# Performance work log

Hardware: AMD Instinct MI355X
Metric: run time of the kernel (lower is better)

The kernel has to match this reference:

```python
"""One inference step (DEPTH=2 layers) of a hybrid causal decoder trunk, run for a prompt group and a sample group with shared weights.

Layer i uses token mixer (i mod 2): layer 0 = multi-scale causal pooling mixer (PoolFormer style), layer 1 = multi-scale retention (RetNet, chunkwise-recurrent form). Every layer: x += mixer(rmsnorm(x)); x += convffn(rmsnorm(x)); x += sigmoid(rmsnorm(x) @ Wg) * (p[i] @ Wp). Final RMSNorm.

Inputs:
  x_prompt (BATCH, SEQ, D_MODEL), x_sample (DEC_BATCH, DEC_SEQ, D_MODEL)
  p_prompt (DEPTH, BATCH, SEQ, PLE_DIM), p_sample (DEPTH, DEC_BATCH, DEC_SEQ, PLE_DIM)
  state_pool (N_POOL_LAYERS, DEC_BATCH, POOL_BUF, D_MODEL): last 15 normalised mixer-input rows
  state_ret (N_RET_LAYERS, DEC_BATCH, RET_HEADS, RET_DK, RET_DV): retention recurrent state
  state_conv (DEPTH, DEC_BATCH, CONV_W-1, 2*FFN_DIM): last 2 up-projected ConvFFN rows
Output tuple:
  (y_prompt (BATCH, SEQ, D_MODEL), y_sample (DEC_BATCH, DEC_SEQ, D_MODEL),
   new_pool_prompt (N_POOL_LAYERS, BATCH, POOL_BUF, D_MODEL), new_pool_sample (N_POOL_LAYERS, DEC_BATCH, POOL_BUF, D_MODEL),
   new_ret_prompt (N_RET_LAYERS, BATCH, RET_HEADS, RET_DK, RET_DV), new_ret_sample (N_RET_LAYERS, DEC_BATCH, RET_HEADS, RET_DK, RET_DV),
   new_conv_prompt (DEPTH, BATCH, CONV_W-1, 2*FFN_DIM), new_conv_sample (DEPTH, DEC_BATCH, CONV_W-1, 2*FFN_DIM))
"""
import jax, jax.numpy as jnp
from jax import lax

D_MODEL = 2048
BATCH = 4
SEQ = 2048
DEPTH = 2
DEC_BATCH = 128
DEC_SEQ = 4
PAST_LEN = 16384

N_MIXERS = 2
N_POOL_LAYERS = (DEPTH + 1) // 2
N_RET_LAYERS = DEPTH // 2
POOL_WINDOWS = (2, 4, 8, 16)
POOL_GROUPS = len(POOL_WINDOWS)
POOL_GW = D_MODEL // POOL_GROUPS
POOL_BUF = max(POOL_WINDOWS) - 1
RET_HEADS = 8
RET_DK = D_MODEL // RET_HEADS
RET_DV = 2 * RET_DK
RET_QK = RET_HEADS * RET_DK
RET_V = RET_HEADS * RET_DV
RET_CHUNK = 128
ROPE_BASE = 10000.0
FFN_DIM = 5632
CONV_W = 3
PLE_DIM = 256
EPS = 1e-6


F32 = jnp.float32


def _rmsnorm(x, g):
    xf = x.astype(F32)
    y = xf * lax.rsqrt(jnp.mean(xf * xf, axis=-1, keepdims=True) + EPS)
    return (y * g.astype(F32)).astype(x.dtype)


def _pool_mixer(h, buf, pos0, w, scale):
    B, T, D = h.shape
    h_ext = jnp.concatenate([buf.astype(h.dtype), h], axis=1)
    cs = jnp.cumsum(h_ext.astype(F32), axis=1)
    cs = jnp.concatenate([jnp.zeros((B, 1, D), F32), cs], axis=1)
    pos = pos0 + jnp.arange(T)
    P = POOL_BUF
    outs = []
    for gi, win in enumerate(POOL_WINDOWS):
        sl = slice(gi * POOL_GW, (gi + 1) * POOL_GW)
        hi = cs[:, P + 1:P + 1 + T, sl]
        lo = cs[:, P + 1 - win:P + 1 - win + T, sl]
        cnt = jnp.minimum(pos + 1, win).astype(F32)[None, :, None]
        d = (hi - lo) / cnt - h[..., sl].astype(F32)
        outs.append(jnp.einsum('btc,cd->btd', d.astype(h.dtype), w[gi]))
    y = jnp.concatenate(outs, axis=-1) * scale
    return y, h_ext[:, -P:]


def _rotary(x, pos):
    half = RET_DK // 2
    inv = ROPE_BASE ** (-jnp.arange(half, dtype=F32) / half)
    ang = pos.astype(F32)[:, None] * inv[None, :]
    cos, sin = jnp.cos(ang), jnp.sin(ang)
    x1, x2 = x[..., :half], x[..., half:]
    return jnp.concatenate([x1 * cos - x2 * sin, x1 * sin + x2 * cos], axis=-1)


def _retention_decays(C):
    log_g = jnp.log1p(-(2.0 ** (-5.0 - jnp.arange(RET_HEADS, dtype=F32))))
    n = jnp.arange(C, dtype=F32)
    diff = n[:, None] - n[None, :]
    intra = jnp.where(diff >= 0, jnp.exp(log_g[:, None, None] * jnp.maximum(diff, 0.0)), 0.0)
    cross = jnp.exp(log_g[:, None] * (n + 1.0))
    kdec = jnp.exp(log_g[:, None] * (C - 1.0 - n))
    sdec = jnp.exp(log_g * C)
    return intra, cross, kdec, sdec


def _retention(h, s0, pos0, w_in, w_out):
    B, T, _ = h.shape
    proj = jnp.einsum('btd,de->bte', h, w_in)
    q = proj[..., :RET_QK]
    k = proj[..., RET_QK:2 * RET_QK]
    v = proj[..., 2 * RET_QK:2 * RET_QK + RET_V]
    g = proj[..., 2 * RET_QK + RET_V:]

    def heads(t, dh):
        return t.reshape(B, T, RET_HEADS, dh).transpose(0, 2, 1, 3).astype(F32)

    pos = pos0 + jnp.arange(T)
    q = _rotary(heads(q, RET_DK), pos)
    k = _rotary(heads(k, RET_DK), pos) * (RET_DK ** -0.5)
    v = heads(v, RET_DV)
    C = RET_CHUNK if T % RET_CHUNK == 0 else T
    nc = T // C
    intra, cross, kdec, sdec = _retention_decays(C)

    def to_chunks(t):
        return jnp.moveaxis(t.reshape(B, RET_HEADS, nc, C, t.shape[-1]), 2, 0)

    def step(S, qkv):
        qc, kc, vc = qkv
        sc = jnp.einsum('bhnk,bhmk->bhnm', qc, kc) * intra
        o = (jnp.einsum('bhnm,bhmv->bhnv', sc, vc)
             + jnp.einsum('bhnk,bhkv->bhnv', qc, S) * cross[None, :, :, None])
        S = sdec[None, :, None, None] * S + jnp.einsum('bhmk,bhmv->bhkv', kc * kdec[None, :, :, None], vc)
        return S, o

    s_new, o = lax.scan(step, s0.astype(F32), (to_chunks(q), to_chunks(k), to_chunks(v)))
    o = jnp.moveaxis(o, 0, 2).reshape(B, RET_HEADS, T, RET_DV)
    mu = jnp.mean(o, axis=-1, keepdims=True)
    var = jnp.mean(jnp.square(o - mu), axis=-1, keepdims=True)
    o = (o - mu) * lax.rsqrt(var + EPS)
    o = o.transpose(0, 2, 1, 3).reshape(B, T, RET_V)
    y = jnp.einsum('btv,vd->btd', (jax.nn.silu(g.astype(F32)) * o).astype(h.dtype), w_out)
    return y, s_new


def _conv_ffn(h, buf, w_up, cw, cb, w_down):
    T = h.shape[1]
    u = jnp.einsum('btd,df->btf', h, w_up)
    u_ext = jnp.concatenate([buf.astype(u.dtype), u], axis=1)
    c = cw[0] * u_ext[:, :T] + cw[1] * u_ext[:, 1:T + 1] + cw[2] * u_ext[:, 2:T + 2] + cb
    gate, up = c[..., :FFN_DIM], c[..., FFN_DIM:]
    y = jnp.einsum('btf,fd->btd', jax.nn.silu(gate) * up, w_down)
    return y, u_ext[:, -(CONV_W - 1):]


def _trunk(x, p, pool_bufs, ret_states, conv_bufs, pos0, norm_mix, norm_ffn, norm_ple, norm_final,
           pool_w, pool_scale, ret_w_in, ret_w_out, ffn_w_up, ffn_conv_w, ffn_conv_b, ffn_w_down,
           ple_w_proj, ple_w_gate):
    new_pool, new_ret, new_conv = [], [], []
    for i in range(DEPTH):
        h = _rmsnorm(x, norm_mix[i])
        j = i // N_MIXERS
        if i % N_MIXERS == 0:
            y, nb = _pool_mixer(h, pool_bufs[j], pos0, pool_w[j], pool_scale[j])
            new_pool.append(nb)
        else:
            y, ns = _retention(h, ret_states[j], pos0, ret_w_in[j], ret_w_out[j])
            new_ret.append(ns)
        x = x + y
        h = _rmsnorm(x, norm_ffn[i])
        y, nc = _conv_ffn(h, conv_bufs[i], ffn_w_up[i], ffn_conv_w[i], ffn_conv_b[i], ffn_w_down[i])
        new_conv.append(nc)
        x = x + y
        gate = jax.nn.sigmoid(jnp.einsum('btd,de->bte', _rmsnorm(x, norm_ple[i]), ple_w_gate[i]).astype(F32))
        emb = jnp.einsum('btp,pd->btd', p[i].astype(x.dtype), ple_w_proj[i])
        x = x + (gate * emb.astype(F32)).astype(x.dtype)
    return _rmsnorm(x, norm_final), jnp.stack(new_pool), jnp.stack(new_ret), jnp.stack(new_conv)


def setup_inputs(seed: int = 0) -> dict:
    key = jax.random.key(seed)
    ks = jax.random.split(key, 24)
    nrm = jax.random.normal
    F2 = 2 * FFN_DIM
    return {
        "x_prompt": nrm(ks[0], (BATCH, SEQ, D_MODEL), F32),
        "x_sample": nrm(ks[1], (DEC_BATCH, DEC_SEQ, D_MODEL), F32),
        "p_prompt": nrm(ks[2], (DEPTH, BATCH, SEQ, PLE_DIM), F32),
        "p_sample": nrm(ks[3], (DEPTH, DEC_BATCH, DEC_SEQ, PLE_DIM), F32),
        "state_pool": nrm(ks[4], (N_POOL_LAYERS, DEC_BATCH, POOL_BUF, D_MODEL), F32),
        "state_ret": 0.1 * nrm(ks[5], (N_RET_LAYERS, DEC_BATCH, RET_HEADS, RET_DK, RET_DV), F32),
        "state_conv": nrm(ks[6], (DEPTH, DEC_BATCH, CONV_W - 1, F2), F32),
        "norm_mix": 1.0 + 0.02 * nrm(ks[7], (DEPTH, D_MODEL), F32),
        "norm_ffn": 1.0 + 0.02 * nrm(ks[8], (DEPTH, D_MODEL), F32),
        "norm_ple": 1.0 + 0.02 * nrm(ks[9], (DEPTH, D_MODEL), F32),
        "norm_final": 1.0 + 0.02 * nrm(ks[10], (D_MODEL,), F32),
        "pool_w": nrm(ks[11], (N_POOL_LAYERS, POOL_GROUPS, POOL_GW, POOL_GW), F32) * POOL_GW ** -0.5,
        "pool_scale": 0.5 + 0.05 * nrm(ks[12], (N_POOL_LAYERS, D_MODEL), F32),
        "ret_w_in": nrm(ks[13], (N_RET_LAYERS, D_MODEL, 2 * RET_QK + 2 * RET_V), F32) * D_MODEL ** -0.5,
        "ret_w_out": nrm(ks[14], (N_RET_LAYERS, RET_V, D_MODEL), F32) * RET_V ** -0.5,
        "ffn_w_up": nrm(ks[15], (DEPTH, D_MODEL, F2), F32) * D_MODEL ** -0.5,
        "ffn_conv_w": 0.5 * nrm(ks[16], (DEPTH, CONV_W, F2), F32),
        "ffn_conv_b": 0.01 * nrm(ks[17], (DEPTH, F2), F32),
        "ffn_w_down": nrm(ks[18], (DEPTH, FFN_DIM, D_MODEL), F32) * FFN_DIM ** -0.5,
        "ple_w_proj": nrm(ks[19], (DEPTH, PLE_DIM, D_MODEL), F32) * PLE_DIM ** -0.5,
        "ple_w_gate": nrm(ks[20], (DEPTH, D_MODEL, D_MODEL), F32) * D_MODEL ** -0.5,
    }


def reference(x_prompt, x_sample, p_prompt, p_sample, state_pool, state_ret, state_conv,
              norm_mix, norm_ffn, norm_ple, norm_final, pool_w, pool_scale, ret_w_in, ret_w_out,
              ffn_w_up, ffn_conv_w, ffn_conv_b, ffn_w_down, ple_w_proj, ple_w_gate):
    dt = x_prompt.dtype
    zero_pool = jnp.zeros((N_POOL_LAYERS, BATCH, POOL_BUF, D_MODEL), dt)
    zero_ret = jnp.zeros((N_RET_LAYERS, BATCH, RET_HEADS, RET_DK, RET_DV), F32)
    zero_conv = jnp.zeros((DEPTH, BATCH, CONV_W - 1, 2 * FFN_DIM), dt)
    y_prompt, pool_p, ret_p, conv_p = _trunk(
        x_prompt, p_prompt, zero_pool, zero_ret, zero_conv, 0,
        norm_mix, norm_ffn, norm_ple, norm_final, pool_w, pool_scale, ret_w_in, ret_w_out,
        ffn_w_up, ffn_conv_w, ffn_conv_b, ffn_w_down, ple_w_proj, ple_w_gate)
    y_sample, pool_s, ret_s, conv_s = _trunk(
        x_sample, p_sample, state_pool, state_ret, state_conv, PAST_LEN,
        norm_mix, norm_ffn, norm_ple, norm_final, pool_w, pool_scale, ret_w_in, ret_w_out,
        ffn_w_up, ffn_conv_w, ffn_conv_b, ffn_w_down, ple_w_proj, ple_w_gate)
    return (y_prompt, y_sample, pool_p, pool_s, ret_p, ret_s, conv_p, conv_s)
```

## Files before the change

kernel.hip:

```cpp
#include <hip/hip_runtime.h>
#include <cstdio>
#include <cstdint>

#ifndef MK_ONE_LAUNCH
#define MK_ONE_LAUNCH 1
#endif

#ifndef PROBE_DUP
#define PROBE_DUP 0
#endif
#define REP(k) _Pragma("unroll") for (int rep_ = 0; rep_ < 1 + ((PROBE_DUP >> (k)) & 1); ++rep_)
#define LAS __attribute__((address_space(3)))
#define GAS __attribute__((address_space(1)))
typedef unsigned short bf16;
typedef short bf16x8 __attribute__((ext_vector_type(8)));
typedef short s16x4 __attribute__((ext_vector_type(4)));
typedef float f32x4 __attribute__((ext_vector_type(4)));
typedef float f32x2 __attribute__((ext_vector_type(2)));
typedef unsigned u32x4 __attribute__((ext_vector_type(4)));
typedef unsigned u32x2 __attribute__((ext_vector_type(2)));
typedef GAS unsigned gu32;

constexpr int D = 2048, NB = 4, SEQ = 2048, DB = 128, DS = 4;
constexpr int MP = NB * SEQ, MS = DB * DS, M = MP + MS;
// ... 35 lines not shown
              WS_XSA + (size_t)M * D * 4 <= WS_XSB && WS_XSB + (size_t)M * D * 4 <= WS_XB0 && WS_XB0 + (size_t)M * D * 2 <= WS_XB1 && WS_XB1 + (size_t)M * D * 2 <= WS_U &&
              WS_U + (size_t)M * F2 * 2 <= WS_ACT && WS_ACT + (size_t)M * FF * 2 <= WS_PROJ && WS_PROJ + (size_t)M * NPROJ * 2 <= WS_OB && WS_OB + (size_t)M * 4096 * 2 <= WS_END, "ws activations");
static_assert(WS_ROPE + (size_t)2 * NPOS * 128 * 4 <= WS_WPOOL && WS_SSQV + 7 * SSQV_STRIDE <= CTL_ZERO_BYTES && (size_t)M * 4 <= SSQV_STRIDE, "ws tables");
constexpr int CW_BAR = 4096, CW_PCNT = 8192;

constexpr int RING_BYTES = 131072, XA_BYTES = 4096, LDSCTL_OFF = RING_BYTES + XA_BYTES, MISC_OFF = LDSCTL_OFF + 320, XCH_OFF = LDSCTL_OFF + 1024, XCH_BYTES = 8192, LDS_BYTES = 147456;

__device__ __forceinline__ unsigned f2bf(float f) { unsigned u = __builtin_bit_cast(unsigned, f); return (u + 0x7fffu + ((u >> 16) & 1u)) >> 16; }
__device__ __forceinline__ unsigned pk2(float lo, float hi) { unsigned r; asm("v_cvt_pk_bf16_f32 %0, %1, %2" : "=v"(r) : "v"(lo), "v"(hi)); return r; }
__device__ __forceinline__ float bflo(unsigned w) { return __builtin_bit_cast(float, w << 16); }
__device__ __forceinline__ float bfhi(unsigned w) { return __builtin_bit_cast(float, w & 0xffff0000u); }
__device__ __forceinline__ float wave_sum(float v) {
#pragma unroll
    for (int o = 1; o < 64; o <<= 1) v += __shfl_xor(v, o);
    return v;
}
__device__ __forceinline__ float fq_reduce(float ss) {
    int l = (int)__builtin_amdgcn_mbcnt_hi(~0u, __builtin_amdgcn_mbcnt_lo(~0u, 0u)); asm volatile("" : "+v"(l));
    ss += __int_as_float(__builtin_amdgcn_ds_bpermute((l ^ 16) << 2, __float_as_int(ss)));
    ss += __int_as_float(__builtin_amdgcn_ds_bpermute((l ^ 32) << 2, __float_as_int(ss)));
    return ss;
}
__device__ __forceinline__ float gamma_l2(int h) {
    float v = -4.580368961e-02f;
    v = (h == 1) ? -2.272007650e-02f : v; v = (h == 2) ? -1.131531323e-02f : v; v = (h == 3) ? -5.646563141e-03f : v; v = (h == 4) ? -2.820519062e-03f : v;
    v = (h == 5) ? -1.409570255e-03f : v; v = (h == 6) ? -7.046129766e-04f : v; v = (h == 7) ? -3.522634716e-04f : v;
    return v;
}
__device__ __forceinline__ float silu_f(float x) { return x * __builtin_amdgcn_rcpf(1.f + __expf(-x)); }
__device__ __forceinline__ float sigmoid_f(float x) { return __builtin_amdgcn_rcpf(1.f + __expf(-x)); }
__device__ __forceinline__ float row_rstd(const float* ssq, int row) { return __builtin_amdgcn_rsqf(ssq[row] * (1.f / D) + EPS); }

namespace pg8 {
constexpr int BM = 256, BK = 64, HALF = 128, HTB = HALF * BK * 2, STAGE_BYTES = 8 * HTB, NXCD = 8, WGM = 8;
__host__ __device__ __forceinline__ int lds_byte(int r, int c) { const int st = (r >> 4) * 2 + (c >> 5), rr = r & 15, cc = c & 31, ob = rr * 64 + cc * 2; return st * 1024 + (ob ^ (((ob >> 9) & 1) << 5)); }
__host__ __device__ __forceinline__ void stage_rc(int b, int& R, int& C) { const int st = b / 1024, sb = b % 1024, swz = sb ^ (((sb >> 9) & 1) << 5); R = (st >> 1) * 16 + swz / 64; C = (st & 1) * 32 + (swz % 64) / 2; }
// ... 85 lines not shown
            const bool last = (t == nt - 2);
            const unsigned a1 = cA + (unsigned)(t + 1) * kstep;
            const unsigned a2 = last ? nA : cA + (unsigned)(t + 2) * kstep, b2 = last ? nB : cB + (unsigned)(t + 2) * kstep, x2 = last ? nX : cX + (unsigned)(t + 2) * kstep;
            const unsigned a3 = a2 + kstep, b3 = b2 + kstep, x3 = x2 + kstep;
            PG8_LDB(B0, 0, 0); PG8_LDB(B1, 0, 1); PG8_SCHED; PG8_LDA(At, 0, 0); PG8_LDX(0); PG8_STAGE(PG8_SA(1, 1), rsA, a1 + hA, voffA);
            PG8_WAIT_VL(); PG8_WAIT_L(0); PG8_BAR; PG8_MMA(0, 0, At, B0); PG8_MMA(0, 1, At, B1); PG8_MMAX(); PG8_BAR; PG8_SCHED;
            PG8_LDA(At, 0, 1); PG8_STAGE(PG8_SB(0, 0), rsB, b2, voffB); PG8_STAGE(PG8_SB(0, 1), rsB, b2 + hB, voffB); PG8_STAGE(PG8_SA(0, 0), rsA, a2, voffA); PG8_STAGEX(0, x2);
            PG8_WAIT_VL(); PG8_WAIT_L(0); PG8_BAR; PG8_MMA(1, 0, At, B0); PG8_MMA(1, 1, At, B1); PG8_BAR; PG8_SCHED;
            PG8_LDB(B0, 1, 0); PG8_LDB(B1, 1, 1); PG8_SCHED; PG8_LDA(At, 1, 0); PG8_LDX(1); PG8_STAGE(PG8_SA(0, 1), rsA, a2 + hA, voffA);
            PG8_WAIT_VL(); PG8_WAIT_L(0); PG8_BAR; PG8_MMA(0, 0, At, B0); PG8_MMA(0, 1, At, B1); PG8_MMAX(); PG8_BAR; PG8_SCHED;
            PG8_LDA(At, 1, 1); PG8_STAGE(PG8_SB(1, 0), rsB, b3, voffB); PG8_STAGE(PG8_SB(1, 1), rsB, b3 + hB, voffB); PG8_STAGE(PG8_SA(1, 0), rsA, a3, voffA); PG8_STAGEX(1, x3);
            PG8_WAIT_VL(); PG8_WAIT_L(0); PG8_BAR; PG8_MMA(1, 0, At, B0); PG8_MMA(1, 1, At, B1); PG8_BAR; PG8_SCHED;
        }
        if (wr == 0) PG8_BAR;
        if constexpr (VAR == 9) { _Pragma("unroll") for (int a_ = 0; a_ < 2; ++a_) _Pragma("unroll") for (int b_ = 0; b_ < 2; ++b_) _Pragma("unroll") for (int c_ = 0; c_ < 2; ++c_) _Pragma("unroll") for (int e_ = 0; e_ < 16; ++e_) { acc[a_][b_][2 * c_ + (e_ >> 3)][(e_ >> 2) & 1][e_ & 3] = acc32[a_][b_][c_][e_]; acc32[a_][b_][c_][e_] = 0.f; } }
        E.template run<XT>(acc, accx, cur, wr, wc, fr, fq);
        if constexpr (Epi::FIN) E.finish(acc, accx, cur, wr, wc, fr, fq, wid);
        if (!has_next) break;
#pragma unroll
        for (int a = 0; a < 2; ++a)
#pragma unroll
            for (int b = 0; b < 2; ++b)
#pragma unroll
                for (int m = 0; m < 4; ++m)
#pragma unroll
                    for (int n = 0; n < 2; ++n) acc[a][b][m][n] = (f32x4){0.f, 0.f, 0.f, 0.f};
        accx[0] = (f32x4){0.f, 0.f, 0.f, 0.f}; accx[1] = (f32x4){0.f, 0.f, 0.f, 0.f};
        cur = nxt; cA = nA; cB = nB; cX = nX; ++ui;
        if (wr == 1) PG8_BAR;
    }
    PG8_WAIT_V(0);
// ... 20 lines not shown
template <int NV> struct PackT;
template <> struct PackT<2> { typedef u32x4 T; static __device__ __forceinline__ T pack(const f32x4* v) { T w; w.x = pk2(v[0][0], v[0][1]); w.y = pk2(v[0][2], v[0][3]); w.z = pk2(v[1][0], v[1][1]); w.w = pk2(v[1][2], v[1][3]); return w; }
    static __device__ __forceinline__ void unpack(T w, f32x4* v) { v[0] = (f32x4){bflo(w.x), bfhi(w.x), bflo(w.y), bfhi(w.y)}; v[1] = (f32x4){bflo(w.z), bfhi(w.z), bflo(w.w), bfhi(w.w)}; } };
template <> struct PackT<1> { typedef u32x2 T; static __device__ __forceinline__ T pack(const f32x4* v) { T w; w.x = pk2(v[0][0], v[0][1]); w.y = pk2(v[0][2], v[0][3]); return w; }
    static __device__ __forceinline__ void unpack(T w, f32x4* v) { v[0] = (f32x4){bflo(w.x), bfhi(w.x), bflo(w.y), bfhi(w.y)}; } };
template <int NV> __device__ __forceinline__ float sumsq(const f32x4* v) { float s = 0.f;
#pragma unroll
    for (int n = 0; n < NV; ++n) s += (v[n][0] * v[n][0] + v[n][1] * v[n][1]) + (v[n][2] * v[n][2] + v[n][3] * v[n][3]);
    return s; }

template <class T> __device__ __forceinline__ T ldg(const void* base, unsigned byteoff) { return *(const T*)((const char*)base + (size_t)byteoff); }
template <class T> __device__ __forceinline__ void stg(void* base, unsigned byteoff, T v) { *(T*)((char*)base + (size_t)byteoff) = v; }
template <class Epi> struct EpiDrive : Epi {
    static constexpr bool FIN = false;
    __device__ __forceinline__ EpiDrive(const Epi& e) : Epi(e) {}
    template <bool XT> __device__ __forceinline__ void run(const Acc& acc, const f32x4 (&accx)[2], const Unit& u, int wr, int wc, int fr, int fq) const {
        asm volatile("" : "+v"(fr), "+v"(fq));
        const int row0 = u.pm * BM + wr * 64 + fr, cseg = wc * 32 + 8 * fq; const bool smp = u.pm >= MP / BM;
        const int rowx = MP + 16 * u.pm + fr, csegx = cseg + 4 * wr;
        float rsv[2][4], rsx = 0.f, ssv[2][4], ssx = 0.f;
        if (Epi::RSTD) {
#pragma unroll
            for (int ai = 0; ai < 2; ++ai)
#pragma unroll
                for (int m = 0; m < 4; ++m) rsv[ai][m] = ldg<float>(this->ssq_in, (unsigned)(row0 + ai * HALF + m * 16) * 4u);
            if (XT) rsx = ldg<float>(this->ssq_in, (unsigned)rowx * 4u); }
        if constexpr (Epi::PRE > 0) {
            f32x4 bufx[Epi::PRE];
            if constexpr (XT) this->template pre<1>(rowx, csegx, u.pn, true, bufx);
#pragma unroll
            for (int ai = 0; ai < 2; ++ai)
#pragma unroll
              for (int mb = 0; mb < 4; mb += Epi::PB) { f32x4 buf[Epi::PB][Epi::PRE];
#pragma unroll
                for (int m = 0; m < Epi::PB; ++m) this->template pre<2>(row0 + ai * HALF + (mb + m) * 16, cseg, u.pn, smp, buf[m]);
#pragma unroll
                for (int m = 0; m < Epi::PB; ++m) { const float rs = Epi::RSTD ? __builtin_amdgcn_rsqf(rsv[ai][mb + m] * (1.f / D) + EPS) : 1.f;
                    ssv[ai][mb + m] = this->template seg<2>(row0 + ai * HALF + (mb + m) * 16, cseg, u.pn, acc[ai][0][mb + m], acc[ai][1][mb + m], rs, smp, buf[m]); } }
            if constexpr (XT) ssx = this->template seg<1>(rowx, csegx, u.pn, &accx[0], &accx[1], Epi::RSTD ? __builtin_amdgcn_rsqf(rsx * (1.f / D) + EPS) : 1.f, true, bufx);
        } else {
#pragma unroll
            for (int ai = 0; ai < 2; ++ai)
#pragma unroll
                for (int m = 0; m < 4; ++m) { const float rs = Epi::RSTD ? __builtin_amdgcn_rsqf(rsv[ai][m] * (1.f / D) + EPS) : 1.f;
                    ssv[ai][m] = this->template seg<2>(row0 + ai * HALF + m * 16, cseg, u.pn, acc[ai][0][m], acc[ai][1][m], rs, smp, nullptr); }
            if constexpr (XT) ssx = this->template seg<1>(rowx, csegx, u.pn, &accx[0], &accx[1], Epi::RSTD ? __builtin_amdgcn_rsqf(rsx * (1.f / D) + EPS) : 1.f, true, nullptr);
        }
        if constexpr (Epi::SSQ) { if (fq == 0) {
#pragma unroll
            for (int ai = 0; ai < 2; ++ai)
#pragma unroll
                for (int m = 0; m < 4; ++m) unsafeAtomicAdd(this->ssq_out + row0 + ai * HALF + m * 16, ssv[ai][m]);
            if (XT) unsafeAtomicAdd(this->ssq_out + rowx, ssx); } }
    }
};

struct EpiBf16 {
    static constexpr bool RSTD = false, SSQ = false; static constexpr int PRE = 0, PB = 1;
    bf16* O; const float* ssq_in;
    template <int NV> __device__ __forceinline__ float seg(int row, int cseg, int pn, const f32x4* v0, const f32x4* v1, float, bool, const f32x4*) const {
        const unsigned ob = (unsigned)(row * D + pn * BM + cseg) * 2u;
        stg(O, ob, PackT<NV>::pack(v0)); stg(O, ob + HALF * 2, PackT<NV>::pack(v1)); return 0.f;
    }
};

struct EpiRes {
    static constexpr bool RSTD = false, SSQ = true; static constexpr int PRE = 4, PB = 4;
    const float* xinP; const float* xinS; const bf16* xbin;
    bf16* xb; float* ssq_out; const float* colscale; const float* ssq_in;
    template <int NV> __device__ __forceinline__ void pre(int row, int cseg, int pn, bool smp, f32x4* buf) const {
        const unsigned oe = (unsigned)(row * D + pn * BM + cseg);
        if (xbin) {
#pragma unroll
            for (int bj = 0; bj < 2; ++bj) {
                if (NV == 2) buf[bj] = __builtin_bit_cast(f32x4, ldg<u32x4>(xbin, (oe + bj * HALF) * 2u));
                else { const u32x2 e2 = ldg<u32x2>(xbin, (oe + bj * HALF) * 2u); buf[bj] = __builtin_bit_cast(f32x4, (u32x4){e2.x, e2.y, 0u, 0u}); } }
        } else {
            const float* xin = smp ? xinS - (size_t)MP * D : xinP;
#pragma unroll
            for (int bj = 0; bj < 2; ++bj)
#pragma unroll
                for (int n = 0; n < NV; ++n) buf[bj * 2 + n] = ldg<f32x4>(xin, (oe + bj * HALF + 4 * n) * 4u);
        }
    }
    template <int NV> __device__ __forceinline__ float seg(int row, int cseg, int pn, const f32x4* v0, const f32x4* v1, float, bool, const f32x4* buf) const {
        const unsigned oe = (unsigned)(row * D + pn * BM + cseg);
        float ss = 0.f;
#pragma unroll
        for (int bj = 0; bj < 2; ++bj) { const f32x4* v = bj ? v1 : v0; f32x4 r[NV], x[2];
            if (xbin) { const u32x4 w = __builtin_bit_cast(u32x4, buf[bj]); x[0] = (f32x4){bflo(w.x), bfhi(w.x), bflo(w.y), bfhi(w.y)}; x[1] = (f32x4){bflo(w.z), bfhi(w.z), bflo(w.w), bfhi(w.w)}; }
            else { x[0] = buf[bj * 2]; x[1] = buf[bj * 2 + 1]; }
#pragma unroll
            for (int n = 0; n < NV; ++n) { f32x4 a = v[n]; if (colscale) a = a * ldg<f32x4>(colscale, (unsigned)(pn * BM + cseg + bj * HALF + 4 * n) * 4u);
                r[n] = x[n] + a; }
            stg(xb, (oe + bj * HALF) * 2u, PackT<NV>::pack(r)); ss += sumsq<NV>(r); }
        ss = fq_reduce(ss);
        return ss;
    }
};

struct EpiUp {
    static constexpr bool RSTD = true, SSQ = false; static constexpr int PRE = 0, PB = 1;
    bf16* U; const float* ssq_in; float* convP; float* convS;
    template <int NV> __device__ __forceinline__ float seg(int row, int cseg, int pn, const f32x4* v0, const f32x4* v1, float rs, bool smp, const f32x4*) const {
        float* cbase = smp ? convS : convP;
        int crow = -1;
        if (!smp) { const int t = row & (SEQ - 1); if (t >= SEQ - 2) crow = (row >> 11) * 2 + (t - (SEQ - 2)); }
        else { const int s_ = row - MP, t = s_ & 3; if (t >= 2) crow = (s_ >> 2) * 2 + (t - 2); }
        const unsigned ub = (unsigned)(row * F2 + pn * BM + cseg) * 2u;
#pragma unroll
        for (int bj = 0; bj < 2; ++bj) { const f32x4* v = bj ? v1 : v0; f32x4 r[NV];
#pragma unroll
            for (int n = 0; n < NV; ++n) r[n] = v[n] * rs;
            stg(U, ub + bj * HALF * 2, PackT<NV>::pack(r));
            if (crow >= 0) {
#pragma unroll
                for (int n = 0; n < NV; ++n) stg(cbase, (unsigned)(crow * F2 + bj * FF + pn * HALF + cseg + 4 * n) * 4u, r[n]); } }
        return 0.f;
    }
};

struct EpiPle {
    static constexpr bool RSTD = true, SSQ = true; static constexpr int PRE = 4, PB = 4;
    const bf16* xbin; const bf16* emb; const float* ssq_in; bf16* xb; float* ssq_out;
    template <int NV> __device__ __forceinline__ void pre(int row, int cseg, int pn, bool, f32x4* buf) const {
        const unsigned oe = (unsigned)(row * D + pn * BM + cseg);
#pragma unroll
        for (int bj = 0; bj < 2; ++bj) {
            if (NV == 2) { buf[bj] = __builtin_bit_cast(f32x4, ldg<u32x4>(xbin, (oe + bj * HALF) * 2u)); buf[2 + bj] = __builtin_bit_cast(f32x4, ldg<u32x4>(emb, (oe + bj * HALF) * 2u)); }
            else { const u32x2 x2 = ldg<u32x2>(xbin, (oe + bj * HALF) * 2u), e2 = ldg<u32x2>(emb, (oe + bj * HALF) * 2u);
                buf[bj] = __builtin_bit_cast(f32x4, (u32x4){x2.x, x2.y, 0u, 0u}); buf[2 + bj] = __builtin_bit_cast(f32x4, (u32x4){e2.x, e2.y, 0u, 0u}); } }
    }
    template <int NV> __device__ __forceinline__ float seg(int row, int cseg, int pn, const f32x4* v0, const f32x4* v1, float rs, bool, const f32x4* buf) const {
        const unsigned oe = (unsigned)(row * D + pn * BM + cseg);
        float ss = 0.f;
#pragma unroll
        for (int bj = 0; bj < 2; ++bj) { const f32x4* v = bj ? v1 : v0; f32x4 r[NV], e[2], x[2];
            const u32x4 xw = __builtin_bit_cast(u32x4, buf[bj]), ew = __builtin_bit_cast(u32x4, buf[2 + bj]);
            x[0] = (f32x4){bflo(xw.x), bfhi(xw.x), bflo(xw.y), bfhi(xw.y)}; x[1] = (f32x4){bflo(xw.z), bfhi(xw.z), bflo(xw.w), bfhi(xw.w)};
            e[0] = (f32x4){bflo(ew.x), bfhi(ew.x), bflo(ew.y), bfhi(ew.y)}; e[1] = (f32x4){bflo(ew.z), bfhi(ew.z), bflo(ew.w), bfhi(ew.w)};
#pragma unroll
            for (int n = 0; n < NV; ++n) { const f32x4 a = v[n] * rs;
#pragma unroll
                for (int k = 0; k < 4; ++k) r[n][k] = x[n][k] + sigmoid_f(a[k]) * e[n][k]; }
            stg(xb, (oe + bj * HALF) * 2u, PackT<NV>::pack(r)); ss += sumsq<NV>(r); }
        ss = fq_reduce(ss);
        return ss;
    }
};

struct EpiPleFin {
    static constexpr bool FIN = true;
    const bf16* xin; const bf16* emb; const float* ssq_in; float* ssq_out; const float* gfin; float* out; unsigned* pcnt; unsigned* tmo;
    template <int NV> struct In { typename PackT<NV>::T x[2], e[2]; };
    template <int NV> __device__ __forceinline__ void load(int row, int cseg, int pn, In<NV>& in) const {
        const unsigned oe = (unsigned)(row * D + pn * BM + cseg);
#pragma unroll
        for (int bj = 0; bj < 2; ++bj) { in.x[bj] = ldg<typename PackT<NV>::T>(xin, (oe + bj * HALF) * 2u); in.e[bj] = ldg<typename PackT<NV>::T>(emb, (oe + bj * HALF) * 2u); }
    }
    template <int NV> __device__ __forceinline__ float row(const In<NV>& in, f32x4* v0, f32x4* v1, float rs) const {
        float ss = 0.f;
#pragma unroll
        for (int bj = 0; bj < 2; ++bj) { f32x4* v = bj ? v1 : v0; f32x4 e[NV], x[NV]; PackT<NV>::unpack(in.e[bj], e); PackT<NV>::unpack(in.x[bj], x);
#pragma unroll
            for (int n = 0; n < NV; ++n) { const f32x4 a = v[n] * rs; f32x4 r;
#pragma unroll
                for (int k = 0; k < 4; ++k) r[k] = x[n][k] + sigmoid_f(a[k]) * e[n][k];
                v[n] = r; ss += (r[0] * r[0] + r[1] * r[1]) + (r[2] * r[2] + r[3] * r[3]); } }
        ss = fq_reduce(ss);
        return ss;
    }
    template <bool XT> __device__ __forceinline__ void run(Acc& acc, f32x4 (&accx)[2], const Unit& u, int wr, int wc, int fr, int fq) const {
        asm volatile("" : "+v"(fr), "+v"(fq));
        const int row0 = u.pm * BM + wr * 64 + fr, cseg = wc * 32 + 8 * fq, rowx = MP + 16 * u.pm + fr, csegx = cseg + 4 * wr;
        float rsv[2][4], ssv[2][4];
#pragma unroll
        for (int ai = 0; ai < 2; ++ai)
#pragma unroll
            for (int m = 0; m < 4; ++m) rsv[ai][m] = ldg<float>(ssq_in, (unsigned)(row0 + ai * HALF + m * 16) * 4u);
        const float rsx = ldg<float>(ssq_in, (unsigned)rowx * 4u);
        In<1> inx; load<1>(rowx, csegx, u.pn, inx);
#pragma unroll
        for (int ai = 0; ai < 2; ++ai) { In<2> in[4];
#pragma unroll
            for (int m = 0; m < 4; ++m) load<2>(row0 + ai * HALF + m * 16, cseg, u.pn, in[m]);
#pragma unroll
            for (int m = 0; m < 4; ++m) ssv[ai][m] = row<2>(in[m], acc[ai][0][m], acc[ai][1][m], __builtin_amdgcn_rsqf(rsv[ai][m] * (1.f / D) + EPS)); }
        const float ssx = row<1>(inx, &accx[0], &accx[1], __builtin_amdgcn_rsqf(rsx * (1.f / D) + EPS));
        if (fq == 0) {
#pragma unroll
            for (int ai = 0; ai < 2; ++ai)
#pragma unroll
                for (int m = 0; m < 4; ++m) unsafeAtomicAdd(ssq_out + row0 + ai * HALF + m * 16, ssv[ai][m]);
            unsafeAtomicAdd(ssq_out + rowx, ssx); }
    }
    __device__ __forceinline__ void finish(Acc& acc, f32x4 (&accx)[2], const Unit& u, int wr, int wc, int fr, int fq, int wid) const {
        asm volatile("s_waitcnt vmcnt(0)\n\ts_barrier" ::: "memory");
        if (wid == 0 && fr == 0 && fq == 0) {
            unsigned* c = pcnt + 64 * u.pm;
            __hip_atomic_fetch_add(c, 1u, __ATOMIC_RELAXED, __HIP_MEMORY_SCOPE_AGENT);
            unsigned sp = 0u;
            while (__hip_atomic_load(c, __ATOMIC_RELAXED, __HIP_MEMORY_SCOPE_AGENT) < 8u) { __builtin_amdgcn_s_sleep(1);
                if (++sp > (1u << 22)) { __hip_atomic_store(tmo, 0x900u | (unsigned)u.pm, __ATOMIC_RELAXED, __HIP_MEMORY_SCOPE_AGENT); break; } }
        }
        asm volatile("s_waitcnt vmcnt(0) lgkmcnt(0)\n\ts_barrier" ::: "memory");
        const int row0 = u.pm * BM + wr * 64 + fr, cseg = wc * 32 + 8 * fq;
        float sq[2][4];
#pragma unroll
        for (int ai = 0; ai < 2; ++ai)
// ... 9 lines not shown
#pragma unroll
        for (int ai = 0; ai < 2; ++ai)
#pragma unroll
            for (int m = 0; m < 4; ++m) { const float rs = __builtin_amdgcn_rsqf(sq[ai][m] * (1.f / D) + EPS); const unsigned oe = (unsigned)((row0 + ai * HALF + m * 16) * D + u.pn * BM + cseg);
#pragma unroll
                for (int bj = 0; bj < 2; ++bj)
#pragma unroll
                    for (int n = 0; n < 2; ++n) stg(out, (oe + bj * HALF + 4 * n) * 4u, acc[ai][bj][m][n] * rs * g4[bj][n]); }
        { const float rs = __builtin_amdgcn_rsqf(sqx * (1.f / D) + EPS); const unsigned oe = (unsigned)(rx * D + u.pn * BM + cseg + 4 * wr);
#pragma unroll
          for (int bj = 0; bj < 2; ++bj) stg(out, (oe + bj * HALF) * 4u, accx[bj] * rs * g4[bj][wr]); }
    }
};

struct EpiRetIn {
    static constexpr bool RSTD = true, SSQ = false; static constexpr int PRE = 0, PB = 1;
    bf16* P; const float* ssq_in; const float* rope;
    template <int NV> __device__ __forceinline__ float seg(int row, int cseg, int pn, const f32x4* v0, const f32x4* v1, float rs, bool smp, const f32x4*) const {
        const int kind = pn < 8 ? 0 : (pn < 16 ? 1 : (pn < 32 ? 2 : 3));
        const unsigned pb = (unsigned)(row * NPROJ + pn * BM + cseg) * 2u;
        f32x4 o1[NV], o2[NV];
        if (kind <= 1) {
            const int pi = smp ? SEQ + ((row - MP) & 3) : (row & (SEQ - 1));
            float sc = rs;
            if (kind == 1) sc *= 0.0625f * (smp ? 1.f : __builtin_amdgcn_exp2f(-(float)((row & 127) + 1) * gamma_l2(pn - 8)));
#pragma unroll
            for (int n = 0; n < NV; ++n) { const f32x4 c = ldg<f32x4>(rope, (unsigned)(pi * 128 + cseg + 4 * n) * 4u), s_ = ldg<f32x4>(rope, (unsigned)((NPOS + pi) * 128 + cseg + 4 * n) * 4u);
                const f32x4 x1 = v0[n] * sc, x2 = v1[n] * sc;
                o1[n] = x1 * c - x2 * s_; o2[n] = x1 * s_ + x2 * c; }
        } else {
#pragma unroll
            for (int n = 0; n < NV; ++n) { o1[n] = v0[n] * rs; o2[n] = v1[n] * rs;
                if (kind == 3) {
#pragma unroll
                    for (int k = 0; k < 4; ++k) { o1[n][k] = silu_f(o1[n][k]); o2[n][k] = silu_f(o2[n][k]); } } }
        }
        stg(P, pb, PackT<NV>::pack(o1)); stg(P, pb + HALF * 2, PackT<NV>::pack(o2)); return 0.f;
    }
};

#ifndef ROT_DPP
#define ROT_DPP 1
#endif
#if ROT_DPP
__device__ __forceinline__ float rot1(float x, int) { return __int_as_float(__builtin_amdgcn_update_dpp(0, __float_as_int(x), 0x121  , 0xf, 0xf, false)); }
#else
__device__ __forceinline__ float rot1(float x, int addr) { return __int_as_float(__builtin_amdgcn_ds_bpermute(addr, __float_as_int(x))); }
#endif
__device__ __forceinline__ f32x4 rot4(f32x4 v, int addr) { f32x4 r; r.x = rot1(v.x, addr); r.y = rot1(v.y, addr); r.z = rot1(v.z, addr); r.w = rot1(v.w, addr); return r; }
__device__ __forceinline__ f32x4 sel4(bool c, f32x4 a, f32x4 b) { return (f32x4){c ? a[0] : b[0], c ? a[1] : b[1], c ? a[2] : b[2], c ? a[3] : b[3]}; }
struct EpiUpAct {
    static constexpr bool FIN = false;
// ... 79 lines not shown
                        }
                    } else {
                        const unsigned so = (unsigned)(((row - MP) >> 2) * 2 * F2 + f4) * 4u;
                        const f32x4 s0g = ldg<f32x4>(sconv, so), s1g = ldg<f32x4>(sconv, so + F2 * 4u), s0u = ldg<f32x4>(sconv, so + FF * 4u), s1u = ldg<f32x4>(sconv, so + (F2 + FF) * 4u);
                        p1g = sel4(t1, rg, s1g); p1u = sel4(t1, ru, s1u);
                        const f32x4 r1g = rot4(p1g, baddr), r1u = rot4(p1u, baddr);
                        p2g = sel4(t1, r1g, s0g); p2u = sel4(t1, r1u, s0u);
                    }
                    rgp = rg; rup = ru;
                    const f32x4 gg = wg[0] * p2g + wg[1] * p1g + wg[2] * cg + bg, uu = wu[0] * p2u + wu[1] * p1u + wu[2] * cu + bu;
                    u32x2 w; w.x = pk2(silu_f(gg[0]) * uu[0], silu_f(gg[1]) * uu[1]); w.y = pk2(silu_f(gg[2]) * uu[2], silu_f(gg[3]) * uu[3]);
                    stg(ACT, (unsigned)(row * FF + f4) * 2u, w);
                }
        }
    }
    template <bool XT> __device__ __forceinline__ void run(Acc& acc, f32x4 (&)[2], const Unit& u, int wr, int wc, int fr, int fq) const { tile(acc, u, wr, wc, fr, fq); }
};
}

#define XB_TMO      128
#define XB_XCNT(j)  (256  + 64 * (j))
#define XB_XSUB(j)  (1280 + 64 * (j))
#define XB_XGEN(j)  (2304 + 64 * (j))
#define XB_TOP      3328
#define XB_TOPGEN   3392
#define XCD_BAR_WORDS 3456
#define XB_SPIN_CAP (1u << 22)
__device__ __forceinline__ unsigned xb_ld(unsigned* p)              { return __hip_atomic_load(p, __ATOMIC_RELAXED, __HIP_MEMORY_SCOPE_AGENT); }
__device__ __forceinline__ unsigned xb_add(unsigned* p, unsigned v) { return __hip_atomic_fetch_add(p, v, __ATOMIC_RELAXED, __HIP_MEMORY_SCOPE_AGENT); }
__device__ __forceinline__ unsigned xb_xcc_id() { return (unsigned)__builtin_amdgcn_s_getreg((3 << 11) | 20) & 0xFu; }
#define XB_SPIN(cond, bar) do { unsigned _sp = 0; while (cond) { __builtin_amdgcn_s_sleep(1); \
// ... 536 lines not shown
    if (IN(1)) REP(1) {
        { constexpr int NN_ = D; pg8::Gemm g{(const bf16*)(ws + WS_DPRE), (const bf16*)(ws + WS_WPOOL), D, 512, 2}; GEMM_RUN(true, EpiRes, {args.in[0], args.in[1], nullptr, XB0, SSQO(0), args.in[12], nullptr}); }
    }
    SEAM(1);
    if (IN(2)) REP(2) { constexpr int NN_ = F2; pg8::Gemm g{XB0, (const bf16*)(ws + WS_WUP), D, D, 0}; S.init(M, NN_, G, (int)blockIdx.x); const pg8::EpiUpAct E{(bf16*)(ws + WS_ACT), SSQV(0), args.out + O_CP, args.out + O_CS, args.in[16], args.in[17], args.in[6], (float*)(ws + WS_UBND), (LAS float*)(lds + XCH_OFF)}; pg8::gemm_phase<pg8::EpiUpAct, false>(lds, g, S, E, wave_s); }
    if (IN(2)) EMB_FILL(0);
#if defined(PROBE_VAR)
    if (IN(2)) { pg8::Gemm g{XB0, (const bf16*)(ws + WS_WUP), D, D, 0}; S.init(M, F2, G, (int)blockIdx.x); const pg8::EpiBf16 e_{(bf16*)(ws + WS_U + 16 * MiB), nullptr}; const pg8::EpiDrive<pg8::EpiBf16> E(e_); pg8::gemm_phase<pg8::EpiDrive<pg8::EpiBf16>, false, PROBE_VAR>(lds, g, S, E, wave_s); }
#endif
    SEAM2(2, 4);
    if (IN(4)) REP(4) { constexpr int NN_ = D; { pg8::Unit u_; S.init(MP, D, G, (int)blockIdx.x); for (int i = 0; S.next(i, u_); ++i) act_fixup(args, 0, u_.pm, wave_s); asm volatile("s_waitcnt vmcnt(0)" ::: "memory"); __syncthreads(); }
        pg8::Gemm g{(const bf16*)(ws + WS_ACT), (const bf16*)(ws + WS_WDN), FF, FF, 0}; GEMM_RUN(true, EpiRes, {nullptr, nullptr, XB0, XB1, SSQO(1), nullptr, nullptr}); }
    SEAM(4);
    if (IN(5)) REP(5) { constexpr int NN_ = D; pg8::Gemm g{XB1, (const bf16*)(ws + WS_WG), D, D, 0}; GEMM_RUN(true, EpiPle, {XB1, (const bf16*)(ws + WS_EMB0), SSQV(1), XB0, SSQO(2)}); }
    SEAM(5);
    if (IN(6)) REP(6) { constexpr int NN_ = NPROJ; pg8::Gemm g{XB0, (const bf16*)(ws + WS_WIN), D, D, 0}; GEMM_RUN(true, EpiRetIn, {(bf16*)(ws + WS_PROJ), SSQV(2), (const float*)(ws + WS_ROPE)}); }
    SEAM(6);
    if (IN(7)) REP(7) {
        const int bx = blockIdx.x, half = (bx >> 3) & 1, rank = (bx >> 4) * 8 + (bx & 7), nh = G / 2;
        if (G % 16 != 0) { for (int it = bx; it < NB * RH * 8; it += G) ret_prompt_item(args, lds, it, wave_s); __syncthreads(); for (int it = bx; it < DB * RH; it += G) ret_sample_item(args, lds, it, wave_s); }
        else if (half == 0) {
            const int prank = (G == 256) ? (((bx & 7) * 2 + (bx >> 7)) * 8 + ((bx >> 4) & 7)) : rank;
            REP(16) for (int it = prank; it < NB * RH * 8; it += nh) ret_prompt_item(args, lds, it, wave_s); }
        else { REP(17) for (int it = rank; it < DB * RH; it += nh) ret_sample_item(args, lds, it, wave_s); }
    }
    SEAM(7);
    if (IN(8)) gn_phase(args, wave_s);
    SEAM(8);
    if (IN(9)) REP(9) { constexpr int NN_ = D; pg8::Gemm g{(const bf16*)(ws + WS_OB), (const bf16*)(ws + WS_WOUT), 4096, 4096, 0}; GEMM_RUN(true, EpiRes, {nullptr, nullptr, XB0, XB1, SSQO(3), nullptr, nullptr}); }
    SEAM(9);
    if (IN(10)) REP(10) { constexpr int NN_ = F2; pg8::Gemm g{XB1, (const bf16*)(ws + WS_WUP) + (size_t)F2 * D, D, D, 0}; S.init(M, NN_, G, (int)blockIdx.x); const pg8::EpiUpAct E{(bf16*)(ws + WS_ACT), SSQV(3), args.out + O_CP + (size_t)NB * 2 * F2, args.out + O_CS + (size_t)DB * 2 * F2, args.in[16] + (size_t)3 * F2, args.in[17] + F2, args.in[6] + (size_t)DB * 2 * F2, (float*)(ws + WS_UBND), (LAS float*)(lds + XCH_OFF)}; pg8::gemm_phase<pg8::EpiUpAct, false>(lds, g, S, E, wave_s); }
// ... 41 lines not shown
```

Measured before the change: 2.345 ms.

## Split GEMM epilogue into tile/strip paths, fold row-sumsq atomics, stagger phase start

Splits the GEMM epilogue driver into a separate main-tile path and an extra-strip path. Each segment now reduces its row sum of squares with shuffles and issues the atomic add itself, instead of collecting per-row values and issuing atomics in a batch at the end. Separately, blocks sleep for a blockIdx-dependent delay before the retention input projection GEMM phase, staggering their start. The aim is to cut register pressure in the epilogue and spread contention on the shared weights at phase start; the cost is idle time from the sleeps and more scattered atomics.

```diff
diff --git a/kernel.hip b/kernel.hip
--- a/kernel.hip
+++ b/kernel.hip
@@ -73,12 +73,6 @@
 #pragma unroll
     for (int o = 1; o < 64; o <<= 1) v += __shfl_xor(v, o);
     return v;
-}
-__device__ __forceinline__ float fq_reduce(float ss) {
-    int l = (int)__builtin_amdgcn_mbcnt_hi(~0u, __builtin_amdgcn_mbcnt_lo(~0u, 0u)); asm volatile("" : "+v"(l));
-    ss += __int_as_float(__builtin_amdgcn_ds_bpermute((l ^ 16) << 2, __float_as_int(ss)));
-    ss += __int_as_float(__builtin_amdgcn_ds_bpermute((l ^ 32) << 2, __float_as_int(ss)));
-    return ss;
 }
 __device__ __forceinline__ float gamma_l2(int h) {
     float v = -4.580368961e-02f;
@@ -194,7 +188,8 @@
         }
         if (wr == 0) PG8_BAR;
         if constexpr (VAR == 9) { _Pragma("unroll") for (int a_ = 0; a_ < 2; ++a_) _Pragma("unroll") for (int b_ = 0; b_ < 2; ++b_) _Pragma("unroll") for (int c_ = 0; c_ < 2; ++c_) _Pragma("unroll") for (int e_ = 0; e_ < 16; ++e_) { acc[a_][b_][2 * c_ + (e_ >> 3)][(e_ >> 2) & 1][e_ & 3] = acc32[a_][b_][c_][e_]; acc32[a_][b_][c_][e_] = 0.f; } }
-        E.template run<XT>(acc, accx, cur, wr, wc, fr, fq);
+        E.tile(acc, cur, wr, wc, fr, fq);
+        if constexpr (XT) E.strip(accx, cur, wr, wc, fr, fq);
         if constexpr (Epi::FIN) E.finish(acc, accx, cur, wr, wc, fr, fq, wid);
         if (!has_next) break;
 #pragma unroll
@@ -245,20 +240,15 @@
 template <class Epi> struct EpiDrive : Epi {
     static constexpr bool FIN = false;
     __device__ __forceinline__ EpiDrive(const Epi& e) : Epi(e) {}
-    template <bool XT> __device__ __forceinline__ void run(const Acc& acc, const f32x4 (&accx)[2], const Unit& u, int wr, int wc, int fr, int fq) const {
-        asm volatile("" : "+v"(fr), "+v"(fq));
+    __device__ __forceinline__ void tile(const Acc& acc, const Unit& u, int wr, int wc, int fr, int fq) const {
         const int row0 = u.pm * BM + wr * 64 + fr, cseg = wc * 32 + 8 * fq; const bool smp = u.pm >= MP / BM;
-        const int rowx = MP + 16 * u.pm + fr, csegx = cseg + 4 * wr;
-        float rsv[2][4], rsx = 0.f, ssv[2][4], ssx = 0.f;
+        float rsv[2][4];
         if (Epi::RSTD) {
 #pragma unroll
             for (int ai = 0; ai < 2; ++ai)
 #pragma unroll
-                for (int m = 0; m < 4; ++m) rsv[ai][m] = ldg<float>(this->ssq_in, (unsigned)(row0 + ai * HALF + m * 16) * 4u);
-            if (XT) rsx = ldg<float>(this->ssq_in, (unsigned)rowx * 4u); }
+                for (int m = 0; m < 4; ++m) rsv[ai][m] = ldg<float>(this->ssq_in, (unsigned)(row0 + ai * HALF + m * 16) * 4u); }
         if constexpr (Epi::PRE > 0) {
-            f32x4 bufx[Epi::PRE];
-            if constexpr (XT) this->template pre<1>(rowx, csegx, u.pn, true, bufx);
 #pragma unroll
             for (int ai = 0; ai < 2; ++ai)
 #pragma unroll
@@ -267,36 +257,34 @@
                 for (int m = 0; m < Epi::PB; ++m) this->template pre<2>(row0 + ai * HALF + (mb + m) * 16, cseg, u.pn, smp, buf[m]);
 #pragma unroll
                 for (int m = 0; m < Epi::PB; ++m) { const float rs = Epi::RSTD ? __builtin_amdgcn_rsqf(rsv[ai][mb + m] * (1.f / D) + EPS) : 1.f;
-                    ssv[ai][mb + m] = this->template seg<2>(row0 + ai * HALF + (mb + m) * 16, cseg, u.pn, acc[ai][0][mb + m], acc[ai][1][mb + m], rs, smp, buf[m]); } }
-            if constexpr (XT) ssx = this->template seg<1>(rowx, csegx, u.pn, &accx[0], &accx[1], Epi::RSTD ? __builtin_amdgcn_rsqf(rsx * (1.f / D) + EPS) : 1.f, true, bufx);
+                    this->template seg<2>(row0 + ai * HALF + (mb + m) * 16, cseg, u.pn, acc[ai][0][mb + m], acc[ai][1][mb + m], rs, smp, buf[m]); } }
         } else {
 #pragma unroll
             for (int ai = 0; ai < 2; ++ai)
 #pragma unroll
                 for (int m = 0; m < 4; ++m) { const float rs = Epi::RSTD ? __builtin_amdgcn_rsqf(rsv[ai][m] * (1.f / D) + EPS) : 1.f;
-                    ssv[ai][m] = this->template seg<2>(row0 + ai * HALF + m * 16, cseg, u.pn, acc[ai][0][m], acc[ai][1][m], rs, smp, nullptr); }
-            if constexpr (XT) ssx = this->template seg<1>(rowx, csegx, u.pn, &accx[0], &accx[1], Epi::RSTD ? __builtin_amdgcn_rsqf(rsx * (1.f / D) + EPS) : 1.f, true, nullptr);
+                    this->template seg<2>(row0 + ai * HALF + m * 16, cseg, u.pn, acc[ai][0][m], acc[ai][1][m], rs, smp, nullptr); }
         }
-        if constexpr (Epi::SSQ) { if (fq == 0) {
-#pragma unroll
-            for (int ai = 0; ai < 2; ++ai)
-#pragma unroll
-                for (int m = 0; m < 4; ++m) unsafeAtomicAdd(this->ssq_out + row0 + ai * HALF + m * 16, ssv[ai][m]);
-            if (XT) unsafeAtomicAdd(this->ssq_out + rowx, ssx); } }
+    }
+    __device__ __forceinline__ void strip(const f32x4 (&accx)[2], const Unit& u, int wr, int wc, int fr, int fq) const {
+        const int row = MP + 16 * u.pm + fr, cseg = wc * 32 + 8 * fq + 4 * wr;
+        const float rs = Epi::RSTD ? __builtin_amdgcn_rsqf(ldg<float>(this->ssq_in, (unsigned)row * 4u) * (1.f / D) + EPS) : 1.f;
+        if constexpr (Epi::PRE > 0) { f32x4 buf[Epi::PRE]; this->template pre<1>(row, cseg, u.pn, true, buf); this->template seg<1>(row, cseg, u.pn, &accx[0], &accx[1], rs, true, buf); }
+        else this->template seg<1>(row, cseg, u.pn, &accx[0], &accx[1], rs, true, nullptr);
     }
 };
 
 struct EpiBf16 {
-    static constexpr bool RSTD = false, SSQ = false; static constexpr int PRE = 0, PB = 1;
+    static constexpr bool RSTD = false; static constexpr int PRE = 0, PB = 1;
     bf16* O; const float* ssq_in;
-    template <int NV> __device__ __forceinline__ float seg(int row, int cseg, int pn, const f32x4* v0, const f32x4* v1, float, bool, const f32x4*) const {
+    template <int NV> __device__ __forceinline__ void seg(int row, int cseg, int pn, const f32x4* v0, const f32x4* v1, float, bool, const f32x4*) const {
         const unsigned ob = (unsigned)(row * D + pn * BM + cseg) * 2u;
-        stg(O, ob, PackT<NV>::pack(v0)); stg(O, ob + HALF * 2, PackT<NV>::pack(v1)); return 0.f;
+        stg(O, ob, PackT<NV>::pack(v0)); stg(O, ob + HALF * 2, PackT<NV>::pack(v1));
     }
 };
 
 struct EpiRes {
-    static constexpr bool RSTD = false, SSQ = true; static constexpr int PRE = 4, PB = 4;
+    static constexpr bool RSTD = false; static constexpr int PRE = 4, PB = 4;
     const float* xinP; const float* xinS; const bf16* xbin;
     bf16* xb; float* ssq_out; const float* colscale; const float* ssq_in;
     template <int NV> __device__ __forceinline__ void pre(int row, int cseg, int pn, bool smp, f32x4* buf) const {
@@ -314,7 +302,7 @@
                 for (int n = 0; n < NV; ++n) buf[bj * 2 + n] = ldg<f32x4>(xin, (oe + bj * HALF + 4 * n) * 4u);
         }
     }
-    template <int NV> __device__ __forceinline__ float seg(int row, int cseg, int pn, const f32x4* v0, const f32x4* v1, float, bool, const f32x4* buf) const {
+    template <int NV> __device__ __forceinline__ void seg(int row, int cseg, int pn, const f32x4* v0, const f32x4* v1, float, bool, const f32x4* buf) const {
         const unsigned oe = (unsigned)(row * D + pn * BM + cseg);
         float ss = 0.f;
 #pragma unroll
@@ -325,15 +313,15 @@
             for (int n = 0; n < NV; ++n) { f32x4 a = v[n]; if (colscale) a = a * ldg<f32x4>(colscale, (unsigned)(pn * BM + cseg + bj * HALF + 4 * n) * 4u);
                 r[n] = x[n] + a; }
             stg(xb, (oe + bj * HALF) * 2u, PackT<NV>::pack(r)); ss += sumsq<NV>(r); }
-        ss = fq_reduce(ss);
-        return ss;
+        ss += __shfl_xor(ss, 16); ss += __shfl_xor(ss, 32);
+        if ((__builtin_amdgcn_mbcnt_hi(~0u, __builtin_amdgcn_mbcnt_lo(~0u, 0u)) >> 4) == 0u) unsafeAtomicAdd(ssq_out + row, ss);
     }
 };
 
 struct EpiUp {
-    static constexpr bool RSTD = true, SSQ = false; static constexpr int PRE = 0, PB = 1;
+    static constexpr bool RSTD = true; static constexpr int PRE = 0, PB = 1;
     bf16* U; const float* ssq_in; float* convP; float* convS;
-    template <int NV> __device__ __forceinline__ float seg(int row, int cseg, int pn, const f32x4* v0, const f32x4* v1, float rs, bool smp, const f32x4*) const {
+    template <int NV> __device__ __forceinline__ void seg(int row, int cseg, int pn, const f32x4* v0, const f32x4* v1, float rs, bool smp, const f32x4*) const {
         float* cbase = smp ? convS : convP;
         int crow = -1;
         if (!smp) { const int t = row & (SEQ - 1); if (t >= SEQ - 2) crow = (row >> 11) * 2 + (t - (SEQ - 2)); }
@@ -347,12 +335,11 @@
             if (crow >= 0) {
 #pragma unroll
                 for (int n = 0; n < NV; ++n) stg(cbase, (unsigned)(crow * F2 + bj * FF + pn * HALF + cseg + 4 * n) * 4u, r[n]); } }
-        return 0.f;
     }
 };
 
 struct EpiPle {
-    static constexpr bool RSTD = true, SSQ = true; static constexpr int PRE = 4, PB = 4;
+    static constexpr bool RSTD = true; static constexpr int PRE = 4, PB = 4;
     const bf16* xbin; const bf16* emb; const float* ssq_in; bf16* xb; float* ssq_out;
     template <int NV> __device__ __forceinline__ void pre(int row, int cseg, int pn, bool, f32x4* buf) const {
         const unsigned oe = (unsigned)(row * D + pn * BM + cseg);
@@ -362,7 +349,7 @@
             else { const u32x2 x2 = ldg<u32x2>(xbin, (oe + bj * HALF) * 2u), e2 = ldg<u32x2>(emb, (oe + bj * HALF) * 2u);
                 buf[bj] = __builtin_bit_cast(f32x4, (u32x4){x2.x, x2.y, 0u, 0u}); buf[2 + bj] = __builtin_bit_cast(f32x4, (u32x4){e2.x, e2.y, 0u, 0u}); } }
     }
-    template <int NV> __device__ __forceinline__ float seg(int row, int cseg, int pn, const f32x4* v0, const f32x4* v1, float rs, bool, const f32x4* buf) const {
+    template <int NV> __device__ __forceinline__ void seg(int row, int cseg, int pn, const f32x4* v0, const f32x4* v1, float rs, bool, const f32x4* buf) const {
         const unsigned oe = (unsigned)(row * D + pn * BM + cseg);
         float ss = 0.f;
 #pragma unroll
@@ -375,55 +362,50 @@
 #pragma unroll
                 for (int k = 0; k < 4; ++k) r[n][k] = x[n][k] + sigmoid_f(a[k]) * e[n][k]; }
             stg(xb, (oe + bj * HALF) * 2u, PackT<NV>::pack(r)); ss += sumsq<NV>(r); }
-        ss = fq_reduce(ss);
-        return ss;
+        ss += __shfl_xor(ss, 16); ss += __shfl_xor(ss, 32);
+        if ((__builtin_amdgcn_mbcnt_hi(~0u, __builtin_amdgcn_mbcnt_lo(~0u, 0u)) >> 4) == 0u) unsafeAtomicAdd(ssq_out + row, ss);
     }
 };
 
 struct EpiPleFin {
     static constexpr bool FIN = true;
     const bf16* xin; const bf16* emb; const float* ssq_in; float* ssq_out; const float* gfin; float* out; unsigned* pcnt; unsigned* tmo;
-    template <int NV> struct In { typename PackT<NV>::T x[2], e[2]; };
-    template <int NV> __device__ __forceinline__ void load(int row, int cseg, int pn, In<NV>& in) const {
+    template <int NV> __device__ __forceinline__ float row(int row, int cseg, int pn, f32x4* v0, f32x4* v1, float rs) const {
         const unsigned oe = (unsigned)(row * D + pn * BM + cseg);
-#pragma unroll
-        for (int bj = 0; bj < 2; ++bj) { in.x[bj] = ldg<typename PackT<NV>::T>(xin, (oe + bj * HALF) * 2u); in.e[bj] = ldg<typename PackT<NV>::T>(emb, (oe + bj * HALF) * 2u); }
-    }
-    template <int NV> __device__ __forceinline__ float row(const In<NV>& in, f32x4* v0, f32x4* v1, float rs) const {
+        f32x4 xb_[2][NV]; typename PackT<NV>::T eb[2], xw[2];
+#pragma unroll
+        for (int bj = 0; bj < 2; ++bj) { eb[bj] = ldg<typename PackT<NV>::T>(emb, (oe + bj * HALF) * 2u); xw[bj] = ldg<typename PackT<NV>::T>(xin, (oe + bj * HALF) * 2u); }
+#pragma unroll
+        for (int bj = 0; bj < 2; ++bj) PackT<NV>::unpack(xw[bj], xb_[bj]);
         float ss = 0.f;
 #pragma unroll
-        for (int bj = 0; bj < 2; ++bj) { f32x4* v = bj ? v1 : v0; f32x4 e[NV], x[NV]; PackT<NV>::unpack(in.e[bj], e); PackT<NV>::unpack(in.x[bj], x);
+        for (int bj = 0; bj < 2; ++bj) { f32x4* v = bj ? v1 : v0; f32x4 e[NV]; PackT<NV>::unpack(eb[bj], e);
 #pragma unroll
             for (int n = 0; n < NV; ++n) { const f32x4 a = v[n] * rs; f32x4 r;
 #pragma unroll
-                for (int k = 0; k < 4; ++k) r[k] = x[n][k] + sigmoid_f(a[k]) * e[n][k];
+                for (int k = 0; k < 4; ++k) r[k] = xb_[bj][n][k] + sigmoid_f(a[k]) * e[n][k];
                 v[n] = r; ss += (r[0] * r[0] + r[1] * r[1]) + (r[2] * r[2] + r[3] * r[3]); } }
-        ss = fq_reduce(ss);
+        ss += __shfl_xor(ss, 16); ss += __shfl_xor(ss, 32);
         return ss;
     }
-    template <bool XT> __device__ __forceinline__ void run(Acc& acc, f32x4 (&accx)[2], const Unit& u, int wr, int wc, int fr, int fq) const {
-        asm volatile("" : "+v"(fr), "+v"(fq));
-        const int row0 = u.pm * BM + wr * 64 + fr, cseg = wc * 32 + 8 * fq, rowx = MP + 16 * u.pm + fr, csegx = cseg + 4 * wr;
-        float rsv[2][4], ssv[2][4];
+    __device__ __forceinline__ void tile(Acc& acc, const Unit& u, int wr, int wc, int fr, int fq) const {
+        const int row0 = u.pm * BM + wr * 64 + fr, cseg = wc * 32 + 8 * fq;
+        float rsv[2][4];
 #pragma unroll
         for (int ai = 0; ai < 2; ++ai)
 #pragma unroll
             for (int m = 0; m < 4; ++m) rsv[ai][m] = ldg<float>(ssq_in, (unsigned)(row0 + ai * HALF + m * 16) * 4u);
-        const float rsx = ldg<float>(ssq_in, (unsigned)rowx * 4u);
-        In<1> inx; load<1>(rowx, csegx, u.pn, inx);
-#pragma unroll
-        for (int ai = 0; ai < 2; ++ai) { In<2> in[4];
-#pragma unroll
-            for (int m = 0; m < 4; ++m) load<2>(row0 + ai * HALF + m * 16, cseg, u.pn, in[m]);
-#pragma unroll
-            for (int m = 0; m < 4; ++m) ssv[ai][m] = row<2>(in[m], acc[ai][0][m], acc[ai][1][m], __builtin_amdgcn_rsqf(rsv[ai][m] * (1.f / D) + EPS)); }
-        const float ssx = row<1>(inx, &accx[0], &accx[1], __builtin_amdgcn_rsqf(rsx * (1.f / D) + EPS));
-        if (fq == 0) {
-#pragma unroll
-            for (int ai = 0; ai < 2; ++ai)
-#pragma unroll
-                for (int m = 0; m < 4; ++m) unsafeAtomicAdd(ssq_out + row0 + ai * HALF + m * 16, ssv[ai][m]);
-            unsafeAtomicAdd(ssq_out + rowx, ssx); }
+#pragma unroll
+        for (int ai = 0; ai < 2; ++ai)
+#pragma unroll
+            for (int m = 0; m < 4; ++m) { const int r_ = row0 + ai * HALF + m * 16;
+                const float ss = row<2>(r_, cseg, u.pn, acc[ai][0][m], acc[ai][1][m], __builtin_amdgcn_rsqf(rsv[ai][m] * (1.f / D) + EPS));
+                if (fq == 0) unsafeAtomicAdd(ssq_out + r_, ss); }
+    }
+    __device__ __forceinline__ void strip(f32x4 (&accx)[2], const Unit& u, int wr, int wc, int fr, int fq) const {
+        const int r_ = MP + 16 * u.pm + fr, cseg = wc * 32 + 8 * fq + 4 * wr;
+        const float ss = row<1>(r_, cseg, u.pn, &accx[0], &accx[1], __builtin_amdgcn_rsqf(ldg<float>(ssq_in, (unsigned)r_ * 4u) * (1.f / D) + EPS));
+        if (fq == 0) unsafeAtomicAdd(ssq_out + r_, ss);
     }
     __device__ __forceinline__ void finish(Acc& acc, f32x4 (&accx)[2], const Unit& u, int wr, int wc, int fr, int fq, int wid) const {
         asm volatile("s_waitcnt vmcnt(0)\n\ts_barrier" ::: "memory");
@@ -463,9 +445,9 @@
 };
 
 struct EpiRetIn {
-    static constexpr bool RSTD = true, SSQ = false; static constexpr int PRE = 0, PB = 1;
+    static constexpr bool RSTD = true; static constexpr int PRE = 0, PB = 1;
     bf16* P; const float* ssq_in; const float* rope;
-    template <int NV> __device__ __forceinline__ float seg(int row, int cseg, int pn, const f32x4* v0, const f32x4* v1, float rs, bool smp, const f32x4*) const {
+    template <int NV> __device__ __forceinline__ void seg(int row, int cseg, int pn, const f32x4* v0, const f32x4* v1, float rs, bool smp, const f32x4*) const {
         const int kind = pn < 8 ? 0 : (pn < 16 ? 1 : (pn < 32 ? 2 : 3));
         const unsigned pb = (unsigned)(row * NPROJ + pn * BM + cseg) * 2u;
         f32x4 o1[NV], o2[NV];
@@ -484,7 +466,7 @@
 #pragma unroll
                     for (int k = 0; k < 4; ++k) { o1[n][k] = silu_f(o1[n][k]); o2[n][k] = silu_f(o2[n][k]); } } }
         }
-        stg(P, pb, PackT<NV>::pack(o1)); stg(P, pb + HALF * 2, PackT<NV>::pack(o2)); return 0.f;
+        stg(P, pb, PackT<NV>::pack(o1)); stg(P, pb + HALF * 2, PackT<NV>::pack(o2));
     }
 };
 
@@ -594,7 +576,7 @@
                 }
         }
     }
-    template <bool XT> __device__ __forceinline__ void run(Acc& acc, f32x4 (&)[2], const Unit& u, int wr, int wc, int fr, int fq) const { tile(acc, u, wr, wc, fr, fq); }
+    __device__ __forceinline__ void strip(const f32x4 (&)[2], const Unit&, int, int, int, int) const {}
 };
 }
 
@@ -1161,7 +1143,8 @@
     SEAM(4);
     if (IN(5)) REP(5) { constexpr int NN_ = D; pg8::Gemm g{XB1, (const bf16*)(ws + WS_WG), D, D, 0}; GEMM_RUN(true, EpiPle, {XB1, (const bf16*)(ws + WS_EMB0), SSQV(1), XB0, SSQO(2)}); }
     SEAM(5);
-    if (IN(6)) REP(6) { constexpr int NN_ = NPROJ; pg8::Gemm g{XB0, (const bf16*)(ws + WS_WIN), D, D, 0}; GEMM_RUN(true, EpiRetIn, {(bf16*)(ws + WS_PROJ), SSQV(2), (const float*)(ws + WS_ROPE)}); }
+#define STAGGER(n) do { const int sj_ = ((int)blockIdx.x >> 3) & 7; for (int si_ = 0; si_ < sj_; ++si_) __builtin_amdgcn_s_sleep(n); } while (0)
+    if (IN(6)) REP(6) { constexpr int NN_ = NPROJ; STAGGER(39); pg8::Gemm g{XB0, (const bf16*)(ws + WS_WIN), D, D, 0}; GEMM_RUN(true, EpiRetIn, {(bf16*)(ws + WS_PROJ), SSQV(2), (const float*)(ws + WS_ROPE)}); }
     SEAM(6);
     if (IN(7)) REP(7) {
         const int bx = blockIdx.x, half = (bx >> 3) & 1, rank = (bx >> 4) * 8 + (bx & 7), nh = G / 2;
```

Measured after the change: 2.335 ms. About the same (-0.4%).
